# Performance work log

Hardware: AMD Instinct MI355X
Metric: run time of the kernel (lower is better)

The kernel has to match this reference:

```python
"""One inference step of a hybrid decoder layer stack (Hymba-style parallel head groups).

Each layer: x + W_o [ GLA_heads(RMSNorm(x)) ; ConformerConv_groups(RMSNorm(x)) ]  (one combined input
projection whose columns are partitioned between the two mixers, one output projection), then
x + SwiGLU(RMSNorm(x)).  A final RMSNorm ends the trunk.

Inputs:
  x_prompt   (BATCH, SEQ, D_MODEL)         new sequences, positions 0..SEQ-1
  x_sample   (DEC_BATCH, DEC_SEQ, D_MODEL) new tokens at positions PAST_LEN..PAST_LEN+DEC_SEQ-1
  state_gla  (DEPTH, DEC_BATCH, N_HEADS_A, HEAD_K, HEAD_V)  GLA recurrent matrix state
  state_conv (DEPTH, DEC_BATCH, CONV_W-1, D_CONV)           last CONV_W-1 GLU outputs (depthwise conv input)
  weights (leading DEPTH axis except norm_final)
Outputs (tuple):
  y_prompt          (BATCH, SEQ, D_MODEL)
  y_sample          (DEC_BATCH, DEC_SEQ, D_MODEL)
  new_gla_prompt    (DEPTH, BATCH, N_HEADS_A, HEAD_K, HEAD_V)
  new_conv_prompt   (DEPTH, BATCH, CONV_W-1, D_CONV)
  new_gla_sample    (DEPTH, DEC_BATCH, N_HEADS_A, HEAD_K, HEAD_V)
  new_conv_sample   (DEPTH, DEC_BATCH, CONV_W-1, D_CONV)
"""
import jax, jax.numpy as jnp
from jax import lax
import numpy as np

D_MODEL = 2048
BATCH = 4
SEQ = 2048
DEPTH = 1
DEC_BATCH = 128
DEC_SEQ = 1

D_MIX = D_MODEL
D_A = D_MIX // 2
D_CONV = D_MIX - D_A
N_HEADS_A = 4
HEAD_V = D_A // N_HEADS_A
D_K = D_A // 2
HEAD_K = D_K // N_HEADS_A
GATE_RANK = 16
GATE_NORM = 16.0
CHUNK = 16
CONV_W = 31
D_FF = ((8 * D_MODEL // 3 + 255) // 256) * 256
IN_SIZES = (D_K, D_K, D_A, GATE_RANK, D_A, 2 * D_CONV)
IN_COLS = sum(IN_SIZES)
IN_SPLITS = tuple(int(s) for s in np.cumsum(IN_SIZES)[:-1])
RMS_EPS = 1e-6
LN_EPS = 1e-5


def rmsnorm(x, g):
    xf = x.astype(jnp.float32)
    y = xf * lax.rsqrt(jnp.mean(xf * xf, axis=-1, keepdims=True) + RMS_EPS)
    return (y * g.astype(jnp.float32)).astype(x.dtype)


def layernorm(x, g, b):
    xf = x.astype(jnp.float32)
    mu = jnp.mean(xf, axis=-1, keepdims=True)
    xc = xf - mu
    y = xc * lax.rsqrt(jnp.mean(xc * xc, axis=-1, keepdims=True) + LN_EPS)
    return (y * g.astype(jnp.float32) + b.astype(jnp.float32)).astype(x.dtype)


def gla_recurrence(q, k, v, log_a, s0):
    """Per-token gated linear attention S_t = diag(a_t) S_{t-1} + k_t^T v_t, o_t = q_t S_t,
    evaluated in chunks of CHUNK tokens (exact per-token causality inside each chunk).
    q,k,log_a: (B,T,H,DK); v: (B,T,H,DV); s0: (B,H,DK,DV). Returns o (B,T,H,DV) f32, S (B,H,DK,DV) f32."""
    B, T, H, DK = q.shape
    DV = v.shape[-1]
    n = -(-T // CHUNK)
    pad = n * CHUNK - T
    padf = lambda a: jnp.pad(a.astype(jnp.float32), ((0, 0), (0, pad), (0, 0), (0, 0)))
    to_chunks = lambda a: padf(a).reshape(B, n, CHUNK, H, a.shape[-1]).transpose(1, 0, 3, 2, 4)
    qc, kc, vc, gc = to_chunks(q), to_chunks(k), to_chunks(v), to_chunks(log_a)
    causal = jnp.tril(jnp.ones((CHUNK, CHUNK), dtype=bool))[:, :, None]

    def step(S, inp):
        qi, ki, vi, gi = inp
        b = jnp.cumsum(gi, axis=-2)
        diff = b[..., :, None, :] - b[..., None, :, :]
        decay = jnp.exp(jnp.where(causal, diff, -jnp.inf))
        A = jnp.einsum('bhid,bhjd,bhijd->bhij', qi, ki, decay)
        o = jnp.einsum('bhij,bhjv->bhiv', A, vi) + jnp.einsum('bhid,bhdv->bhiv', qi * jnp.exp(b), S)
        b_last = b[..., -1:, :]
        S = jnp.exp(b_last[..., 0, :])[..., None] * S + jnp.einsum(
            'bhjd,bhjv->bhdv', ki * jnp.exp(b_last - b), vi)
        return S, o

    S, o = lax.scan(step, s0.astype(jnp.float32), (qc, kc, vc, gc))
    o = o.transpose(1, 0, 3, 2, 4).reshape(B, n * CHUNK, H, DV)[:, :T]
    return o, S


def causal_depthwise_conv(u, buf, w, b):
    """u: (B,T,C) new rows; buf: (B,CONV_W-1,C) previous rows; w: (CONV_W,C); b: (C,)."""
    full = jnp.concatenate([buf.astype(u.dtype), u], axis=1)
    y = lax.conv_general_dilated(
        full, w.astype(u.dtype)[:, None, :], window_strides=(1,), padding='VALID',
        dimension_numbers=('NWC', 'WIO', 'NWC'), feature_group_count=u.shape[-1])
    return y + b.astype(u.dtype), full[:, -(CONV_W - 1):]


def hybrid_layer(x, s_gla, s_conv, norm_mix, w_in, w_gate_up, b_gate, gla_norm,
                 conv_w, conv_b, conv_ln_g, conv_ln_b, w_out, norm_ffn, w_ffn_in, w_ffn_out):
    B, T, _ = x.shape
    h = rmsnorm(x, norm_mix)
    z = h @ w_in
    q, k, v, g_lr, g_out, u = jnp.split(z, IN_SPLITS, axis=-1)
    q = q.reshape(B, T, N_HEADS_A, HEAD_K) * (HEAD_K ** -0.5)
    k = k.reshape(B, T, N_HEADS_A, HEAD_K)
    v = v.reshape(B, T, N_HEADS_A, HEAD_V)
    gate_logit = (g_lr @ w_gate_up + b_gate).astype(jnp.float32)
    log_a = (jax.nn.log_sigmoid(gate_logit) / GATE_NORM).reshape(B, T, N_HEADS_A, HEAD_K)
    o, S_new = gla_recurrence(q, k, v, log_a, s_gla)
    o = rmsnorm(o, gla_norm) * jax.nn.silu(g_out.reshape(B, T, N_HEADS_A, HEAD_V).astype(jnp.float32))
    o_a = o.reshape(B, T, D_A).astype(x.dtype)
    ua, ug = jnp.split(u, 2, axis=-1)
    glu = ua * jax.nn.sigmoid(ug)
    c, conv_buf_new = causal_depthwise_conv(glu, s_conv, conv_w, conv_b)
    c = jax.nn.silu(layernorm(c, conv_ln_g, conv_ln_b))
    x = x + jnp.concatenate([o_a, c], axis=-1) @ w_out
    hf = rmsnorm(x, norm_ffn) @ w_ffn_in
    f_gate, f_up = jnp.split(hf, 2, axis=-1)
    x = x + (jax.nn.silu(f_gate) * f_up) @ w_ffn_out
    return x, S_new.astype(x.dtype), conv_buf_new.astype(x.dtype)


def setup_inputs(seed: int = 0) -> dict:
    key = jax.random.key(seed)
    ks = jax.random.split(key, 20)
    nrm = lambda k, shape, s: jax.random.normal(k, shape, jnp.float32) * s
    return {
        "x_prompt": nrm(ks[0], (BATCH, SEQ, D_MODEL), 1.0),
        "x_sample": nrm(ks[1], (DEC_BATCH, DEC_SEQ, D_MODEL), 1.0),
        "state_gla": nrm(ks[2], (DEPTH, DEC_BATCH, N_HEADS_A, HEAD_K, HEAD_V), 0.5),
        "state_conv": nrm(ks[3], (DEPTH, DEC_BATCH, CONV_W - 1, D_CONV), 0.5),
        "norm_mix": 1.0 + nrm(ks[4], (DEPTH, D_MODEL), 0.02),
        "w_in": nrm(ks[5], (DEPTH, D_MODEL, IN_COLS), D_MODEL ** -0.5),
        "w_gate_up": nrm(ks[6], (DEPTH, GATE_RANK, D_K), GATE_RANK ** -0.5),
        "b_gate": nrm(ks[7], (DEPTH, D_K), 0.1),
        "gla_norm": 1.0 + nrm(ks[8], (DEPTH, HEAD_V), 0.02),
        "conv_w": nrm(ks[9], (DEPTH, CONV_W, D_CONV), CONV_W ** -0.5),
        "conv_b": nrm(ks[10], (DEPTH, D_CONV), 0.01),
        "conv_ln_g": 1.0 + nrm(ks[11], (DEPTH, D_CONV), 0.02),
        "conv_ln_b": nrm(ks[12], (DEPTH, D_CONV), 0.01),
        "w_out": nrm(ks[13], (DEPTH, D_MIX, D_MODEL), D_MIX ** -0.5),
        "norm_ffn": 1.0 + nrm(ks[14], (DEPTH, D_MODEL), 0.02),
        "w_ffn_in": nrm(ks[15], (DEPTH, D_MODEL, 2 * D_FF), D_MODEL ** -0.5),
        "w_ffn_out": nrm(ks[16], (DEPTH, D_FF, D_MODEL), D_FF ** -0.5),
        "norm_final": 1.0 + nrm(ks[17], (D_MODEL,), 0.02),
    }


def reference(x_prompt, x_sample, state_gla, state_conv, norm_mix, w_in, w_gate_up, b_gate,
              gla_norm, conv_w, conv_b, conv_ln_g, conv_ln_b, w_out, norm_ffn, w_ffn_in,
              w_ffn_out, norm_final):
    yp, ys = x_prompt, x_sample
    bp = x_prompt.shape[0]
    gla_p, conv_p, gla_s, conv_s = [], [], [], []
    for l in range(DEPTH):
        params = (norm_mix[l], w_in[l], w_gate_up[l], b_gate[l], gla_norm[l], conv_w[l], conv_b[l],
                  conv_ln_g[l], conv_ln_b[l], w_out[l], norm_ffn[l], w_ffn_in[l], w_ffn_out[l])
        s0 = jnp.zeros((bp, N_HEADS_A, HEAD_K, HEAD_V), jnp.float32)
        c0 = jnp.zeros((bp, CONV_W - 1, D_CONV), x_prompt.dtype)
        yp, sp, cp = hybrid_layer(yp, s0, c0, *params)
        ys, ss, cs = hybrid_layer(ys, state_gla[l], state_conv[l], *params)
        gla_p.append(sp)
        conv_p.append(cp)
        gla_s.append(ss)
        conv_s.append(cs)
    yp = rmsnorm(yp, norm_final)
    ys = rmsnorm(ys, norm_final)
    return (yp, ys, jnp.stack(gla_p), jnp.stack(conv_p), jnp.stack(gla_s), jnp.stack(conv_s))
```

## Files before the change

### kernel.hip

```cpp
#include <hip/hip_runtime.h>
#include <cstdio>
#include <cstdint>
constexpr int PG8_DUMMY = 0;
namespace pg8 {
#define PG8_LAS __attribute__((address_space(3)))
typedef unsigned short bf16_t;
typedef short bf16x8 __attribute__((ext_vector_type(8)));
typedef float f32x4 __attribute__((ext_vector_type(4)));
typedef unsigned u32x4 __attribute__((ext_vector_type(4)));
constexpr int BM = 256, BK = 64, HALF = 128, HTB = HALF * BK * 2  , STAGE_BYTES = 8 * HTB, NXCD = 8, WGM = 8;

__host__ __device__ __forceinline__ int lds_byte(int r, int c) { const int st = (r >> 4) * 2 + (c >> 5), rr = r & 15, cc = c & 31, ob = rr * 64 + cc * 2; return st * 1024 + (ob ^ (((ob >> 9) & 1) << 5)); }
__host__ __device__ __forceinline__ void stage_rc(int b, int& R, int& C) { const int st = b / 1024, sb = b % 1024, swz = sb ^ (((sb >> 9) & 1) << 5); R = (st >> 1) * 16 + swz / 64; C = (st & 1) * 32 + (swz % 64) / 2; }
__host__ __device__ __forceinline__ int perm32(int rho) { const int n = rho >> 4, i = rho & 15; return 8 * (i >> 2) + 4 * n + (i & 3); }

struct Unit { int pm, pn, k0, nk, mode, slot; };
struct Gemm { const bf16_t* A; const bf16_t* Bt; int M, N, K; };

struct StaticOrder {
    static constexpr bool SK = false;
    int nM, nN, nwg, G, c;
    __host__ __device__ __forceinline__ void init(int M, int N, int G_, int c_) { nM = M / BM; nN = N / BM; nwg = nM * nN; G = G_; c = c_; }
    __host__ __device__ __forceinline__ bool next(int i, Unit& u) const {
        const long L = (long)i * G + c; const bool ok = L < nwg;
// ... 258 lines not shown
typedef short bf16x8 __attribute__((ext_vector_type(8)));
typedef GAS unsigned gu32;
typedef GAS unsigned long long gu64;
#define RLX_AGENT __ATOMIC_RELAXED, __HIP_MEMORY_SCOPE_AGENT
#define LDS_WAIT() asm volatile("s_waitcnt lgkmcnt(0)" ::: "memory")
#define VM_WAIT() asm volatile("s_waitcnt vmcnt(0)" ::: "memory")
__device__ __forceinline__ unsigned f2bf(float f) { unsigned u = __builtin_bit_cast(unsigned, f); return (u + 0x7fffu + ((u >> 16) & 1u)) >> 16; }
__device__ __forceinline__ unsigned pk2(float lo, float hi) { return f2bf(lo) | (f2bf(hi) << 16); }
__device__ __forceinline__ float bf2f(unsigned short b) { return __builtin_bit_cast(float, (unsigned)b << 16); }
__device__ __forceinline__ float bflo(unsigned w) { return __builtin_bit_cast(float, w << 16); }
__device__ __forceinline__ float bfhi(unsigned w) { return __builtin_bit_cast(float, w & 0xffff0000u); }
__device__ __forceinline__ float sigmoid_f(float x) { return __builtin_amdgcn_rcpf(1.0f + __expf(-x)); }
__device__ __forceinline__ float silu_f(float x) { return x * sigmoid_f(x); }
__device__ __forceinline__ float logsigmoid_f(float x) { return fminf(x, 0.f) - log1pf(__expf(-fabsf(x))); }
#define XB_TMO      128
#define XB_XCNT(j)  (256  + 64 * (j))
#define XB_XSUB(j)  (1280 + 64 * (j))
#define XB_XGEN(j)  (2304 + 64 * (j))
#define XB_TOP      3328
#define XB_TOPGEN   3392
#define XCD_BAR_WORDS 3456
#define XB_SPIN_CAP (1u << 18)

__device__ __forceinline__ unsigned xb_ld(unsigned* p)              { return __hip_atomic_load(p, __ATOMIC_RELAXED, __HIP_MEMORY_SCOPE_AGENT); }
__device__ __forceinline__ unsigned xb_add(unsigned* p, unsigned v) { return __hip_atomic_fetch_add(p, v, __ATOMIC_RELAXED, __HIP_MEMORY_SCOPE_AGENT); }
__device__ __forceinline__ unsigned xb_xcc_id() { return (unsigned)__builtin_amdgcn_s_getreg((3 << 11) | 20) & 0xFu; }
#define XB_SPIN(cond, bar) do { unsigned _sp = 0; while (cond) { __builtin_amdgcn_s_sleep(1); \
    if ((++_sp & 255u) == 0u) { if (xb_ld(&(bar)[XB_TMO])) break; if (_sp > XB_SPIN_CAP) { atomicAdd(&(bar)[XB_TMO], 1u); break; } } } } while (0)

struct XcdBarrier {
    unsigned* bar; unsigned x;
    volatile LAS unsigned* st;
};

__device__ __forceinline__ XcdBarrier xcd_barrier_post(unsigned* bar, volatile LAS unsigned* st) {
    XcdBarrier b; b.bar = bar; b.x = xb_xcc_id(); b.st = st;
    if (threadIdx.x == 0) (void)xb_add(&bar[XB_XCNT(b.x)], 1u);
    return b;
}
__device__ __forceinline__ void xcd_barrier_complete(unsigned* bar, unsigned x, unsigned& nloc, unsigned& nx) {
    const unsigned G = gridDim.x * gridDim.y * gridDim.z;
    unsigned sum, cnt, mine, sp = 0u;
    for (;;) {
        sum = 0u; cnt = 0u; mine = 0u;
#pragma unroll
        for (unsigned j = 0; j < 16; ++j) { const unsigned c = xb_ld(&bar[XB_XCNT(j)]); sum += c; cnt += (c > 0u) ? 1u : 0u; mine = (j == x) ? c : mine; }
        if (sum == G) break;
        __builtin_amdgcn_s_sleep(1);
        if ((++sp & 255u) == 0u) { if (xb_ld(&bar[XB_TMO])) break; if (sp > XB_SPIN_CAP) { atomicAdd(&bar[XB_TMO], 1u); break; } }
    }
    nloc = mine > 0u ? mine : 1u; nx = cnt > 0u ? cnt : 1u;
}

__device__ __forceinline__ void xcd_barrier(const XcdBarrier& b) {
    asm volatile("s_waitcnt vmcnt(0)" ::: "memory");
    __syncthreads();
    if (threadIdx.x == 0) {
        unsigned* bar = b.bar;
        __builtin_amdgcn_s_waitcnt(0);
        unsigned nloc = b.st[0], nx = b.st[1];
        if (nloc == 0u) { xcd_barrier_complete(bar, b.x, nloc, nx); b.st[0] = nloc; b.st[1] = nx; }
        const unsigned old = xb_add(&bar[XB_XSUB(b.x)], 1u);
        const unsigned gen = old / nloc;
        if (old + 1u == (gen + 1u) * nloc) {
            __builtin_amdgcn_fence(__ATOMIC_RELEASE, "agent");
            asm volatile("s_waitcnt vmcnt(0)" ::: "memory");
            const unsigned og = xb_add(&bar[XB_TOP], 1u);
            const unsigned tg = og / nx;
            if (og + 1u == (tg + 1u) * nx) xb_add(&bar[XB_TOPGEN], 1u);
            else XB_SPIN(xb_ld(&bar[XB_TOPGEN]) == tg, bar);
            __builtin_amdgcn_fence(__ATOMIC_ACQUIRE, "agent");
            xb_add(&bar[XB_XGEN(b.x)], 1u);
            asm volatile("s_waitcnt vmcnt(0)" ::: "memory");
        } else {
            XB_SPIN(xb_ld(&bar[XB_XGEN(b.x)]) == gen, bar);
            __builtin_amdgcn_fence(__ATOMIC_ACQUIRE, "agent");
            asm volatile("s_waitcnt vmcnt(0)" ::: "memory");
        }
    }
    __syncthreads();
}
struct Args { const float* in[18]; float* out; unsigned char* ws; int ph_lo, ph_hi; };
#define P_xp (A.in[0])
#define P_xs (A.in[1])
#define P_sgla (A.in[2])
#define P_sconv (A.in[3])
#define P_norm_mix (A.in[4])
#define P_w_in (A.in[5])
#define P_wgu (A.in[6])
#define P_bgate (A.in[7])
#define P_gla_norm (A.in[8])
#define P_conv_w (A.in[9])
#define P_conv_b (A.in[10])
#define P_ln_g (A.in[11])
#define P_ln_b (A.in[12])
#define P_w_out (A.in[13])
#define P_norm_ffn (A.in[14])
#define P_w_ffn_in (A.in[15])
#define P_w_ffn_out (A.in[16])
#define P_norm_final (A.in[17])
#define P_W1t ((bf16*)(A.ws + WS_W1))
#define P_W2t ((bf16*)(A.ws + WS_W2))
#define P_W3t ((bf16*)(A.ws + WS_W3))
#define P_W4t ((bf16*)(A.ws + WS_W4))
#define P_H ((bf16*)(A.ws + WS_H))
#define P_Z ((bf16*)(A.ws + WS_Z))
#define P_MIX ((bf16*)(A.ws + WS_MIX))
#define P_HID ((bf16*)(A.ws + WS_HID))
#define P_QT ((bf16*)(A.ws + WS_QT))
#define P_KH ((bf16*)(A.ws + WS_KH))
#define P_VT ((bf16*)(A.ws + WS_VT))
#define P_out (A.out)
#define P_O32 ((float*)((unsigned char*)A.out + DO_O32))
#define P_AM ((bf16*)((unsigned char*)A.out + DO_AM))
#define P_DCb ((float*)((unsigned char*)A.out + DO_DC))

struct Frame {
    LAS unsigned char* lds;
    volatile LAS unsigned* MISC;
    gu32* ctl;
    int tid, lane, wave, vcu, G;
};
__device__ __forceinline__ float wave_sum(float v) {
#pragma unroll
    for (int o = 1; o < 64; o <<= 1) v += __shfl_xor(v, o);
    return v;
}
__device__ __forceinline__ float dot4(f32x4 a, f32x4 b) { return (a.x * b.x + a.y * b.y) + (a.z * b.z + a.w * b.w); }

template <int MAP> __device__ __forceinline__ int srccol(int n) {
    if (MAP == 1) return n < 2048 ? n : (n < 5120 ? n + 16 : (n < 5136 ? n - 3072 : -1));
    if (MAP == 3) { const int t = n >> 8, r = n & 255; return r < 128 ? 128 * t + r : DFF + 128 * t + (r - 128); }
    return n;
}
template <int MAP> __device__ __forceinline__ void p0_transpose_item(const float* W, int K, int Nsrc, int Ndst, bf16* WT, LAS float* scr, int item, int lane) {
    const int nblk = Ndst / 32, kb = item / nblk, nb = item % nblk, k0 = 64 * kb, n0 = 32 * nb;
    const int sc = srccol<MAP>(n0 + (lane & 31));
    const float* src = W + (size_t)k0 * Nsrc + (sc >= 0 ? sc : 0);
#pragma unroll 8
    for (int i = 0; i < 32; ++i) { const int kk = 2 * i + (lane >> 5); const float v = src[(size_t)kk * Nsrc]; scr[kk * 33 + (lane & 31)] = sc >= 0 ? v : 0.f; }
    LDS_WAIT(); asm volatile("" ::: "memory");
    const int c = lane & 7;
#pragma unroll
    for (int j = 0; j < 4; ++j) { const int n = (lane >> 3) + 8 * j; const LAS float* s = scr + (8 * c) * 33 + n;
        v4u o; o.x = pk2(s[0 * 33], s[1 * 33]); o.y = pk2(s[2 * 33], s[3 * 33]); o.z = pk2(s[4 * 33], s[5 * 33]); o.w = pk2(s[6 * 33], s[7 * 33]);
        *(GAS v4u*)(WT + (size_t)(n0 + n) * K + k0 + 8 * c) = o; }
    LDS_WAIT(); asm volatile("" ::: "memory");
}
__device__ __forceinline__ void rms_row_to_bf16(const float* xrow, const float* gain, bf16* orow, int lane, const float* part = nullptr, int ns = 0, size_t pstride = 0, float* xout = nullptr) {
    const GAS f32x4* xr = (const GAS f32x4*)xrow + lane; const GAS f32x4* gr = (const GAS f32x4*)gain + lane;
    f32x4 v[8]; float s = 0.f;
#pragma unroll
    for (int j = 0; j < 8; ++j) v[j] = xr[64 * j];
    for (int k = 0; k < ns; ++k) { const GAS f32x4* pr = (const GAS f32x4*)(part + (size_t)k * pstride) + lane;
#pragma unroll
        for (int j = 0; j < 8; ++j) v[j] += pr[64 * j]; }
    if (xout) { GAS f32x4* xo = (GAS f32x4*)xout + lane;
#pragma unroll
        for (int j = 0; j < 8; ++j) xo[64 * j] = v[j]; }
#pragma unroll
    for (int j = 0; j < 8; ++j) s += dot4(v[j], v[j]);
    const float rstd = 1.0f / sqrtf(wave_sum(s) * (1.f / DM) + RMS_EPS);
    GAS v2u* o8 = (GAS v2u*)orow + lane;
#pragma unroll
    for (int j = 0; j < 8; ++j) { const f32x4 g = gr[64 * j]; v2u o; o.x = pk2(v[j].x * rstd * g.x, v[j].y * rstd * g.y); o.y = pk2(v[j].z * rstd * g.z, v[j].w * rstd * g.w); o8[64 * j] = o; }
}
__device__ __forceinline__ void rms_row_inplace(float* xrow, const float* gain, int lane, const float* part = nullptr, int ns = 0, size_t pstride = 0) {
    GAS f32x4* xr = (GAS f32x4*)xrow + lane; const GAS f32x4* gr = (const GAS f32x4*)gain + lane;
    f32x4 v[8]; float s = 0.f;
#pragma unroll
    for (int j = 0; j < 8; ++j) v[j] = xr[64 * j];
    for (int k = 0; k < ns; ++k) { const GAS f32x4* pr = (const GAS f32x4*)(part + (size_t)k * pstride) + lane;
#pragma unroll
        for (int j = 0; j < 8; ++j) v[j] += pr[64 * j]; }
#pragma unroll
    for (int j = 0; j < 8; ++j) s += dot4(v[j], v[j]);
    const float rstd = 1.0f / sqrtf(wave_sum(s) * (1.f / DM) + RMS_EPS);
#pragma unroll
    for (int j = 0; j < 8; ++j) { const f32x4 g = gr[64 * j]; xr[64 * j] = v[j] * rstd * g; }
}
__device__ __forceinline__ void p0_prologue(Frame& F, const Args& A) {
    LAS float* scr = (LAS float*)(F.lds + RING_OFF + F.wave * 16384);
    const int gw = F.vcu * NWAVES + F.wave, NGW = F.G * NWAVES;
    constexpr int I_1 = (DM / 64) * (N1P / 32), I_2 = (DM / 64) * (DM / 32), I_3 = (DM / 64) * (2 * DFF / 32), I_4 = (DFF / 64) * (DM / 32);
    constexpr int NITEMS = I_1 + I_2 + I_3 + I_4;
    for (int it = gw; it < NITEMS; it += NGW) {
        int r = it;
        if (r < I_1) { p0_transpose_item<1>(P_w_in, DM, N1, N1P, P_W1t, scr, r, F.lane); continue; } r -= I_1;
        if (r < I_2) { p0_transpose_item<0>(P_w_out, DM, DM, DM, P_W2t, scr, r, F.lane); continue; } r -= I_2;
        if (r < I_3) { p0_transpose_item<3>(P_w_ffn_in, DM, 2 * DFF, 2 * DFF, P_W3t, scr, r, F.lane); continue; } r -= I_3;
        p0_transpose_item<0>(P_w_ffn_out, DFF, DM, DM, P_W4t, scr, r, F.lane);
    }
    for (int m = gw; m < MPAD; m += NGW) {
        if (m < MR) rms_row_to_bf16(m < MP ? P_xp + (size_t)m * DM : P_xs + (size_t)(m - MP) * DM, P_norm_mix, P_H + (size_t)m * DM, F.lane);
        else { GAS v4u* o = (GAS v4u*)(P_H + (size_t)m * DM) + F.lane;
#pragma unroll
            for (int j = 0; j < 4; ++j) o[64 * j] = (v4u){0u, 0u, 0u, 0u}; }
    }
}

__device__ __forceinline__ void gla_prep_unit(Frame& F, const Args& A, int bh, int c) {
    const int tid = F.tid, b = bh >> 2, h = bh & 3, row0 = b * SEQ + c * CH;
    LAS float* GL = (LAS float*)(F.lds + RING_OFF);
    LAS float* BL = (LAS float*)(F.lds + RING_OFF + 4608);
    LAS bf16* QS = (LAS bf16*)(F.lds + RING_OFF + 8192);
    LAS bf16* KS = (LAS bf16*)(F.lds + RING_OFF + 25600);
    LAS bf16* VR = (LAS bf16*)(F.lds + RING_OFF + 43008);
    const size_t uc = (size_t)bh * NCH + c;
    const bf16* Zc = P_Z + (size_t)row0 * N1P;
    {
        v4u pq[2], pk[2], pv[4];
#pragma unroll
        for (int k = 0; k < 2; ++k) { const int p = tid + 512 * k, i = p >> 4, ch = p & 15;
            pq[k] = *(const GAS v4u*)(Zc + (size_t)i * N1P + ZQ + h * HK + 8 * ch); pk[k] = *(const GAS v4u*)(Zc + (size_t)i * N1P + ZK + h * HK + 8 * ch); }
#pragma unroll
        for (int k = 0; k < 4; ++k) { const int p = tid + 512 * k, i = p >> 5, ch = p & 31; pv[k] = *(const GAS v4u*)(Zc + (size_t)i * N1P + ZV + h * HV + 8 * ch); }
        v4u pg = (v4u){0u, 0u, 0u, 0u};
        if (tid < 128) pg = *(const GAS v4u*)(Zc + (size_t)(tid >> 1) * N1P + ZGL + 8 * (tid & 1));
#pragma unroll
        for (int k = 0; k < 2; ++k) { const int p = tid + 512 * k, i = p >> 4, ch = p & 15; *(LAS v4u*)(QS + i * 136 + 8 * ch) = pq[k]; *(LAS v4u*)(KS + i * 136 + 8 * ch) = pk[k]; }
#pragma unroll
        for (int k = 0; k < 4; ++k) { const int p = tid + 512 * k, i = p >> 5, ch = p & 31; *(LAS v4u*)(VR + i * 264 + 8 * ch) = pv[k]; }
        if (tid < 128) { LAS float* gp = GL + (tid >> 1) * 17 + 8 * (tid & 1);
            gp[0] = bflo(pg.x); gp[1] = bfhi(pg.x); gp[2] = bflo(pg.y); gp[3] = bfhi(pg.y); gp[4] = bflo(pg.z); gp[5] = bfhi(pg.z); gp[6] = bflo(pg.w); gp[7] = bfhi(pg.w); }
    }
    const int d = tid & 127, g = tid >> 7;
    float wg[16];
#pragma unroll
    for (int r = 0; r < 16; ++r) wg[r] = P_wgu[r * DK + h * HK + d];
    const float bg = P_bgate[h * HK + d];
    __syncthreads();
    float bcum[16]; float run = 0.f;
#pragma unroll
    for (int ii = 0; ii < 16; ++ii) { const int i = g * 16 + ii; float x = bg;
#pragma unroll
        for (int r = 0; r < 16; ++r) x += GL[i * 17 + r] * wg[r];
        run += logsigmoid_f(x) * (1.0f / 16.0f); bcum[ii] = run; }
    BL[g * 128 + d] = run;
    __syncthreads();
    float off = 0.f, tot = 0.f;
#pragma unroll
    for (int gg = 0; gg < 4; ++gg) { const float t = BL[gg * 128 + d]; off += (gg < g) ? t : 0.f; tot += t; }
    const float scale = 0.08838834764831845f;
    unsigned khw[8];
#pragma unroll
    for (int ii = 0; ii < 16; ++ii) { const int i = g * 16 + ii; const float bb = bcum[ii] + off;
        const float q = bf2f(QS[i * 136 + d]) * scale * __expf(bb);
        const float kv = bf2f(KS[i * 136 + d]);
        const unsigned qb = f2bf(q), ktb = f2bf(kv * __expf(-bb)), khb = f2bf(kv * __expf(tot - bb));
        QS[i * 136 + d] = (bf16)qb; KS[i * 136 + d] = (bf16)ktb;
        if (ii & 1) khw[ii >> 1] |= khb << 16; else khw[ii >> 1] = khb; }
    { GAS v4u* kp = (GAS v4u*)(P_KH + (uc * 128 + d) * 64 + g * 16);
      kp[0] = (v4u){khw[0], khw[1], khw[2], khw[3]}; kp[1] = (v4u){khw[4], khw[5], khw[6], khw[7]}; }
    if (g == 0) P_DCb[uc * 128 + d] = __expf(tot);
    { const int n = tid & 255, jh = tid >> 8; unsigned vw[16];
#pragma unroll
      for (int jj = 0; jj < 32; ++jj) { const unsigned v = VR[(32 * jh + jj) * 264 + n];
          if (jj & 1) vw[jj >> 1] |= v << 16; else vw[jj >> 1] = v; }
      GAS v4u* vp = (GAS v4u*)(P_VT + (uc * 256 + n) * 64 + 32 * jh);
#pragma unroll
      for (int k = 0; k < 4; ++k) vp[k] = (v4u){vw[4 * k], vw[4 * k + 1], vw[4 * k + 2], vw[4 * k + 3]}; }
    __syncthreads();
    {
#pragma unroll
        for (int k = 0; k < 2; ++k) { const int p = tid + 512 * k, i = p >> 4, s = (p >> 2) & 3, fq = p & 3;
            const v2u lo = *(const LAS v2u*)(QS + i * 136 + 32 * s + 4 * fq), hi = *(const LAS v2u*)(QS + i * 136 + 32 * s + 16 + 4 * fq);
            *(GAS v4u*)(P_QT + (uc * 64 + i) * 128 + 32 * s + 8 * fq) = (v4u){lo.x, lo.y, hi.x, hi.y}; }
    }
    { const int fr = F.lane & 15, fq = F.lane >> 4;
#pragma unroll
      for (int tt = 0; tt < 2; ++tt) { const int id = 2 * F.wave + tt, it = id >> 2, jt = id & 3;
          f32x4 acc = (f32x4){0.f, 0.f, 0.f, 0.f};
          if (jt <= it) {
#pragma unroll
              for (int s = 0; s < 4; ++s) { const bf16x8 a = *(const LAS bf16x8*)(KS + (jt * 16 + fr) * 136 + 32 * s + 8 * fq); const bf16x8 bq = *(const LAS bf16x8*)(QS + (it * 16 + fr) * 136 + 32 * s + 8 * fq);
                  acc = __builtin_amdgcn_mfma_f32_16x16x32_bf16(a, bq, acc, 0, 0, 0); } }
          const int i = it * 16 + fr, j0 = jt * 16 + 4 * fq;
#pragma unroll
          for (int r = 0; r < 4; ++r) if (j0 + r > i) acc[r] = 0.f;
          v2u o; o.x = pk2(acc[0], acc[1]); o.y = pk2(acc[2], acc[3]);
          *(GAS v2u*)(P_AM + (uc * 64 + i) * 64 + j0) = o; } }
    __syncthreads();
}
__device__ __forceinline__ void ln_silu_row(const LAS float* cs, const float* lng, const float* lnb, bf16* orow, int lane) {
    f32x4 x[4]; float s = 0.f;
#pragma unroll
    for (int j = 0; j < 4; ++j) { x[j] = *(const LAS f32x4*)(cs + 256 * j + 4 * lane); s += (x[j].x + x[j].y) + (x[j].z + x[j].w); }
    const float mean = wave_sum(s) * (1.f / DC_); float q = 0.f;
#pragma unroll
    for (int j = 0; j < 4; ++j) { x[j] = x[j] - mean; q += dot4(x[j], x[j]); }
    const float rstd = 1.0f / sqrtf(wave_sum(q) * (1.f / DC_) + LN_EPS);
#pragma unroll
    for (int j = 0; j < 4; ++j) { const f32x4 g = *(const GAS f32x4*)(lng + 256 * j + 4 * lane), bb = *(const GAS f32x4*)(lnb + 256 * j + 4 * lane);
        const f32x4 y = x[j] * rstd * g + bb; v2u o; o.x = pk2(silu_f(y.x), silu_f(y.y)); o.y = pk2(silu_f(y.z), silu_f(y.w));
        *(GAS v2u*)(orow + 256 * j + 4 * lane) = o; }
}
__device__ __forceinline__ void conv_prompt_unit(Frame& F, const Args& A, int b, int tb) {
    LAS float* CS = (LAS float*)(F.lds + RING_OFF);
    const int t0 = tb * 16, c = 2 * F.tid;
    f32x2 wt[31];
#pragma unroll
    for (int w = 0; w < 31; ++w) wt[w] = *(const GAS f32x2*)(P_conv_w + w * DC_ + c);
    const f32x2 bias = *(const GAS f32x2*)(P_conv_b + c);
    f32x2 acc[16];
#pragma unroll
    for (int tt = 0; tt < 16; ++tt) acc[tt] = bias;
#pragma unroll
    for (int r = 0; r < 46; ++r) { const int t = t0 - 30 + r, tc = t < 0 ? 0 : t; const bf16* zr = P_Z + (size_t)(b * SEQ + tc) * N1P;
        const unsigned ua = *(const GAS unsigned*)(zr + ZUA + c), ug = *(const GAS unsigned*)(zr + ZUG + c);
        const float m = t >= 0 ? 1.f : 0.f;
        f32x2 g; g.x = m * bflo(ua) * sigmoid_f(bflo(ug)); g.y = m * bfhi(ua) * sigmoid_f(bfhi(ug));
#pragma unroll
        for (int tt = 0; tt < 16; ++tt) { if (r - tt >= 0 && r - tt < 31) acc[tt] += g * wt[(r - tt >= 0 && r - tt < 31) ? r - tt : 0]; }
        if ((r & 3) == 3) { asm volatile("" ::: "memory"); __builtin_amdgcn_sched_barrier(0); }
    }
#pragma unroll
    for (int tt = 0; tt < 16; ++tt) *(LAS f32x2*)(CS + tt * 1024 + c) = acc[tt];
    __syncthreads();
#pragma unroll
    for (int k = 0; k < 2; ++k) { const int tt = 2 * F.wave + k; ln_silu_row(CS + tt * 1024, P_ln_g, P_ln_b, P_MIX + (size_t)(b * SEQ + t0 + tt) * DM + DA, F.lane); }
    __syncthreads();
}
__device__ __forceinline__ void conv_state_prompt_row(Frame& F, const Args& A, int b, int rr) {
    const bf16* zr = P_Z + (size_t)(b * SEQ + SEQ - 30 + rr) * N1P; float* orow = P_out + O_CP + ((size_t)b * 30 + rr) * DC_;
#pragma unroll
    for (int j = 0; j < 4; ++j) { const int c = 256 * j + 4 * F.lane; const v2u ua = *(const GAS v2u*)(zr + ZUA + c), ug = *(const GAS v2u*)(zr + ZUG + c);
        f32x4 g; g.x = bflo(ua.x) * sigmoid_f(bflo(ug.x)); g.y = bfhi(ua.x) * sigmoid_f(bfhi(ug.x)); g.z = bflo(ua.y) * sigmoid_f(bflo(ug.y)); g.w = bfhi(ua.y) * sigmoid_f(bfhi(ug.y));
        *(GAS f32x4*)(orow + c) = g; }
}
__device__ __forceinline__ void conv_sample_unit(Frame& F, const Args& A, int b) {
    LAS float* CS = (LAS float*)(F.lds + RING_OFF);
    const bf16* zr = P_Z + (size_t)(MP + b) * N1P;
    const int c = 2 * F.tid;
    f32x2 acc = *(const GAS f32x2*)(P_conv_b + c);
    f32x2 hv[30];
#pragma unroll
    for (int w = 0; w < 30; ++w) hv[w] = *(const GAS f32x2*)(P_sconv + ((size_t)b * 30 + w) * DC_ + c);
    const unsigned ua = *(const GAS unsigned*)(zr + ZUA + c), ug = *(const GAS unsigned*)(zr + ZUG + c);
#pragma unroll
    for (int w = 0; w < 30; ++w) { acc += hv[w] * *(const GAS f32x2*)(P_conv_w + w * DC_ + c); if (w >= 1) *(GAS f32x2*)(P_out + O_CS + ((size_t)b * 30 + (w - 1)) * DC_ + c) = hv[w]; }
    f32x2 gl; gl.x = bflo(ua) * sigmoid_f(bflo(ug)); gl.y = bfhi(ua) * sigmoid_f(bfhi(ug));
    acc += gl * *(const GAS f32x2*)(P_conv_w + 30 * DC_ + c);
    *(GAS f32x2*)(P_out + O_CS + ((size_t)b * 30 + 29) * DC_ + c) = gl;
    *(LAS f32x2*)(CS + c) = acc;
    __syncthreads();
    if (F.wave == 0) ln_silu_row(CS, P_ln_g, P_ln_b, P_MIX + (size_t)(MP + b) * DM + DA, F.lane);
    __syncthreads();
}
__device__ __forceinline__ void gla_sample_item(Frame& F, const Args& A, int item) {
    const int b = item >> 2, h = item & 3, tid = F.tid;
    LAS float* AD = (LAS float*)(F.lds + RING_OFF);
    LAS float* KD = AD + 128; LAS float* QD = AD + 256; LAS float* VD = AD + 384;
    LAS float* OP = AD + 640;
    const bf16* zr = P_Z + (size_t)(MP + b) * N1P;
    const int n4 = 4 * F.lane;
    const float* Sin = P_sgla + (size_t)(b * NH + h) * HK * HV; float* Sout = P_out + O_GS + (size_t)(b * NH + h) * HK * HV;
    f32x4 s[16];
#pragma unroll
    for (int dd = 0; dd < 16; ++dd) s[dd] = *(const GAS f32x4*)(Sin + (size_t)(16 * F.wave + dd) * HV + n4);
    if (tid < 128) { const int d = tid; float x = P_bgate[h * HK + d];
#pragma unroll
        for (int r = 0; r < 16; ++r) x += bf2f(zr[ZGL + r]) * P_wgu[r * DK + h * HK + d];
        AD[d] = __expf(logsigmoid_f(x) * (1.0f / 16.0f)); KD[d] = bf2f(zr[ZK + h * HK + d]); QD[d] = bf2f(zr[ZQ + h * HK + d]) * 0.08838834764831845f; }
    else if (tid < 384) { const int n = tid - 128; VD[n] = bf2f(zr[ZV + h * HV + n]); }
    __syncthreads();
    const f32x4 v4 = *(const LAS f32x4*)(VD + n4);
    f32x4 oacc = (f32x4){0.f, 0.f, 0.f, 0.f};
#pragma unroll
    for (int dd = 0; dd < 16; ++dd) { const int d = 16 * F.wave + dd;
        const f32x4 sn = s[dd] * AD[d] + v4 * KD[d]; *(GAS f32x4*)(Sout + (size_t)d * HV + n4) = sn; oacc += sn * QD[d]; }
    *(LAS f32x4*)(OP + F.wave * 256 + n4) = oacc;
    __syncthreads();
    if (F.wave == 0) { f32x4 o4 = (f32x4){0.f, 0.f, 0.f, 0.f};
#pragma unroll
        for (int w = 0; w < 8; ++w) o4 += *(const LAS f32x4*)(OP + w * 256 + n4);
        const float rstd = 1.0f / sqrtf(wave_sum(dot4(o4, o4)) * (1.f / HV) + RMS_EPS);
        const f32x4 gn = *(const GAS f32x4*)(P_gla_norm + n4); const v2u go = *(const GAS v2u*)(zr + ZGO + h * HV + n4);
        v2u o; o.x = pk2(o4.x * rstd * gn.x * silu_f(bflo(go.x)), o4.y * rstd * gn.y * silu_f(bfhi(go.x))); o.y = pk2(o4.z * rstd * gn.z * silu_f(bflo(go.y)), o4.w * rstd * gn.w * silu_f(bfhi(go.y)));
        *(GAS v2u*)(P_MIX + (size_t)(MP + b) * DM + h * HV + n4) = o; }
    __syncthreads();
}
constexpr int SQ_AM = 0, SQ_QT = 9216, SQ_KH = 26624, SQ_VT = 45056, SQ_DC = 49664, SQ_BUF = 50176, SQ_NP = 2848, SQ_LT = 384;
__device__ __forceinline__ void seq_issue(v4u (&R)[8], const bf16* AMc, const bf16* QTc, const bf16* KHc, const bf16* VTc, const float* DCc, int lt) {
#pragma unroll
    for (int k = 0; k < 8; ++k) { const int P = lt + SQ_LT * k; const bf16* src = AMc;
        if (P < 512) src = AMc + (P >> 3) * 64 + (P & 7) * 8;
        else if (P < 1536) { const int q = P - 512; src = QTc + (q >> 4) * 128 + (q & 15) * 8; }
        else if (P < 2560) { const int q = P - 1536; src = KHc + (q >> 3) * 64 + (q & 7) * 8; }
        else if (P < 2816) { const int q = P - 2560; src = VTc + (q >> 3) * 64 + (q & 7) * 8; }
        else if (P < SQ_NP) { const int q = P - 2816; src = (const bf16*)DCc + q * 8; }
        R[k] = *(const GAS v4u*)src; }
}
__device__ __forceinline__ void seq_stash(const v4u (&R)[8], LAS unsigned char* buf, int lt) {
#pragma unroll
    for (int k = 0; k < 8; ++k) { const int P = lt + SQ_LT * k; int dst = 0;
        if (P < 512) dst = SQ_AM + (P >> 3) * 144 + (P & 7) * 16;
        else if (P < 1536) { const int q = P - 512; dst = SQ_QT + (q >> 4) * 272 + (q & 15) * 16; }
        else if (P < 2560) { const int q = P - 1536; dst = SQ_KH + (q >> 3) * 144 + (q & 7) * 16; }
        else if (P < 2816) { const int q = P - 2560; dst = SQ_VT + (q >> 3) * 144 + (q & 7) * 16; }
        else { const int q = P - 2816; dst = SQ_DC + q * 16; }
        if (P < SQ_NP) *(LAS v4u*)(buf + dst) = R[k]; }
}
__device__ __forceinline__ void gla_seq_wg(Frame& F, const Args& A, int item) {
    const int bh = item >> 3, grp = item & 7, b = bh >> 2, h = bh & 3, fr = F.lane & 15, fq = F.lane >> 4;
    LAS unsigned char* lds0 = F.lds + RING_OFF;
    const bool loader = F.wave >= 2; const int lt = F.tid - 128;
    const size_t uc0 = (size_t)bh * NCH;
    const bf16* AM0 = P_AM + uc0 * 64 * 64; const bf16* QT0 = P_QT + uc0 * 64 * 128; const bf16* KH0 = P_KH + uc0 * 128 * 64; const bf16* VT0 = P_VT + uc0 * 256 * 64 + (size_t)(grp * 32) * 64; const float* DC0 = P_DCb + uc0 * 128;
    v4u RA[8], RB[8];
    f32x4 S[8];
#pragma unroll
    for (int dt = 0; dt < 8; ++dt) S[dt] = (f32x4){0.f, 0.f, 0.f, 0.f};
#define SEQ_ISSUE(R, CC) do { const size_t o_ = (size_t)(CC); seq_issue(R, AM0 + o_ * 64 * 64, QT0 + o_ * 64 * 128, KH0 + o_ * 128 * 64, VT0 + o_ * 256 * 64, DC0 + o_ * 128, lt); } while (0)
    if (loader) { SEQ_ISSUE(RA, 0); SEQ_ISSUE(RB, 1); seq_stash(RA, lds0, lt); SEQ_ISSUE(RA, 2); }
    __syncthreads();
    const int n0 = grp * 32 + 16 * F.wave;
#define SEQ_COMPUTE(CC) do { \
            const LAS unsigned char* buf = lds0 + ((CC) & 1) * SQ_BUF; \
            bf16x8 vt[2]; \
_Pragma("unroll") \
            for (int ks = 0; ks < 2; ++ks) vt[ks] = *(const LAS bf16x8*)(buf + SQ_VT + (16 * F.wave + fr) * 144 + (32 * ks + 8 * fq) * 2); \
            f32x4 o[4]; \
_Pragma("unroll") \
            for (int m = 0; m < 4; ++m) { o[m] = (f32x4){0.f, 0.f, 0.f, 0.f}; \
_Pragma("unroll") \
                for (int ks = 0; ks < 2; ++ks) { const bf16x8 a = *(const LAS bf16x8*)(buf + SQ_AM + (16 * m + fr) * 144 + (32 * ks + 8 * fq) * 2); o[m] = __builtin_amdgcn_mfma_f32_16x16x32_bf16(vt[ks], a, o[m], 0, 0, 0); } } \
            bf16x8 sb[4]; \
_Pragma("unroll") \
            for (int s = 0; s < 4; ++s) { v4u w; w.x = pk2(S[2 * s][0], S[2 * s][1]); w.y = pk2(S[2 * s][2], S[2 * s][3]); w.z = pk2(S[2 * s + 1][0], S[2 * s + 1][1]); w.w = pk2(S[2 * s + 1][2], S[2 * s + 1][3]); sb[s] = __builtin_bit_cast(bf16x8, w); } \
_Pragma("unroll") \
            for (int m = 0; m < 4; ++m) \
_Pragma("unroll") \
                for (int s = 0; s < 4; ++s) { const bf16x8 a = *(const LAS bf16x8*)(buf + SQ_QT + (16 * m + fr) * 272 + (32 * s + 8 * fq) * 2); o[m] = __builtin_amdgcn_mfma_f32_16x16x32_bf16(sb[s], a, o[m], 0, 0, 0); } \
_Pragma("unroll") \
            for (int m = 0; m < 4; ++m) *(GAS f32x4*)(P_O32 + (size_t)(b * SEQ + (CC) * CH + 16 * m + fr) * DA + h * HV + n0 + 4 * fq) = o[m]; \
_Pragma("unroll") \
            for (int dt = 0; dt < 8; ++dt) { const f32x4 dc = *(const LAS f32x4*)(buf + SQ_DC + (16 * dt + 4 * fq) * 4); S[dt] = S[dt] * dc; \
_Pragma("unroll") \
                for (int ks = 0; ks < 2; ++ks) { const bf16x8 a = *(const LAS bf16x8*)(buf + SQ_KH + (16 * dt + fr) * 144 + (32 * ks + 8 * fq) * 2); S[dt] = __builtin_amdgcn_mfma_f32_16x16x32_bf16(a, vt[ks], S[dt], 0, 0, 0); } } \
        } while (0)
#pragma unroll 1
    for (int c = 0; c < NCH; c += 2) {
        if (loader) { seq_stash(RB, lds0 + SQ_BUF, lt); if (c + 3 < NCH) SEQ_ISSUE(RB, c + 3); }
        else SEQ_COMPUTE(c);
        __syncthreads();
        if (loader) { if (c + 2 < NCH) seq_stash(RA, lds0, lt); if (c + 4 < NCH) SEQ_ISSUE(RA, c + 4); }
        else SEQ_COMPUTE(c + 1);
        __syncthreads();
    }
#undef SEQ_COMPUTE
#undef SEQ_ISSUE
    if (!loader) {
#pragma unroll
        for (int dt = 0; dt < 8; ++dt)
#pragma unroll
            for (int r = 0; r < 4; ++r) P_out[O_GP + ((size_t)bh * HK + 16 * dt + 4 * fq + r) * HV + n0 + fr] = S[dt][r];
    }
}
__device__ __forceinline__ void gla_onorm_item(Frame& F, const Args& A, int row, int h) {
    const int n4 = 4 * F.lane;
    const f32x4 o4 = *(const GAS f32x4*)(P_O32 + (size_t)row * DA + h * HV + n4);
    const float rstd = 1.0f / sqrtf(wave_sum(dot4(o4, o4)) * (1.f / HV) + RMS_EPS);
    const f32x4 gn = *(const GAS f32x4*)(P_gla_norm + n4); const v2u go = *(const GAS v2u*)(P_Z + (size_t)row * N1P + ZGO + h * HV + n4);
    v2u o; o.x = pk2(o4.x * rstd * gn.x * silu_f(bflo(go.x)), o4.y * rstd * gn.y * silu_f(bfhi(go.x))); o.y = pk2(o4.z * rstd * gn.z * silu_f(bflo(go.y)), o4.w * rstd * gn.w * silu_f(bfhi(go.y)));
    *(GAS v2u*)(P_MIX + (size_t)row * DM + h * HV + n4) = o;
}
constexpr int NKP2 = 2, NKP4 = 4;

#ifndef MK_N_LAUNCHES
#define MK_N_LAUNCHES 1
#endif
constexpr int N_PHASES = 10;
constexpr int N_LAUNCHES = MK_N_LAUNCHES;
__global__ void __launch_bounds__(NWAVES * 64, 2) hymba_fwd(Args args) {
    extern __shared__ __attribute__((aligned(16))) unsigned char lds[];
    Frame F;
    F.lds = (LAS unsigned char*)lds;
    F.MISC = (volatile LAS unsigned*)(F.lds + MISC_OFF);
    F.tid = threadIdx.x; F.lane = F.tid & 63; F.wave = __builtin_amdgcn_readfirstlane(F.tid >> 6);
    F.G = gridDim.x; { const int bx = blockIdx.x; F.vcu = (F.G % 8 == 0) ? (bx % 8) * (F.G / 8) + bx / 8 : bx; }
    const Args& A = args;
    F.ctl = (gu32*)(args.ws + WS_CTL);
    for (int u = F.tid; u < (LDS_BYTES - LDSCTL_OFF) / 4; u += NWAVES * 64) ((LAS unsigned*)(F.lds + LDSCTL_OFF))[u] = 0u;
    __syncthreads();
    XcdBarrier bar; bar.bar = (unsigned*)(F.ctl + CW_BAR); bar.x = 0; bar.st = nullptr;
    if (N_LAUNCHES == 1) bar = xcd_barrier_post((unsigned*)(F.ctl + CW_BAR), F.MISC + 8);
    const int lo = args.ph_lo, hi = args.ph_hi;
#ifndef REP_MASK
#define REP_MASK 0
#endif
#define REPS(k) (((REP_MASK >> (k)) & 1) ? 2 : 1)
#ifndef P2A_REP
#define P2A_REP 0
#endif
#ifndef P2A_MASK
#define P2A_MASK 15
#endif
#ifndef PH_MASK
#define PH_MASK 0x3ff
#endif
#define IN(k) (((PH_MASK >> (k)) & 1) && lo <= (k) && (k) < hi)
#define SEAM(k) do { if (IN(k) && IN((k) + 1)) xcd_barrier(bar); } while (0)
    const int gw = F.vcu * NWAVES + F.wave, NGW = F.G * NWAVES;

    if (IN(0)) for (int rep_ = 0; rep_ < REPS(0); ++rep_) { p0_prologue(F, A); }
    SEAM(0);
    if (IN(1)) for (int rep_ = 0; rep_ < REPS(1); ++rep_) {
        pg8::Gemm g{P_H, P_W1t, MPAD, N1P, DM}; pg8::StaticOrder S; S.init(MPAD, N1P, F.G, (int)blockIdx.x);
        pg8::EpiStoreBf16 E{P_Z, N1P};
        pg8::gemm_phase<pg8::EpiStoreBf16, pg8::StaticOrder, true, true>(F.lds + RING_OFF, g, S, E);
    }
    SEAM(1);
    if (IN(2)) for (int rep_ = 0; rep_ < REPS(2); ++rep_) {
        constexpr int U_PREP = NB * NH * NCH, U_CONVP = NB * (SEQ / 16), U_CONVS = MS, U_GLAS = MS * NH;
        for (int q_ = 0; q_ < ((P2A_REP & 1) ? 2 : 1); ++q_) if (P2A_MASK & 1) { for (int r = F.vcu; r < U_GLAS; r += F.G) gla_sample_item(F, A, r); }
        for (int q_ = 0; q_ < ((P2A_REP & 2) ? 2 : 1); ++q_) if (P2A_MASK & 2) { for (int r = F.vcu; r < U_PREP; r += F.G) gla_prep_unit(F, A, r / NCH, r % NCH); }
        for (int q_ = 0; q_ < ((P2A_REP & 4) ? 2 : 1); ++q_) if (P2A_MASK & 4) { for (int r = F.vcu; r < U_CONVP; r += F.G) conv_prompt_unit(F, A, r / (SEQ / 16), r % (SEQ / 16)); }
        { const int gw2 = F.vcu * NWAVES + F.wave; for (int r = gw2; r < NB * 30; r += F.G * NWAVES) conv_state_prompt_row(F, A, r / 30, r % 30); }
        for (int q_ = 0; q_ < ((P2A_REP & 8) ? 2 : 1); ++q_) if (P2A_MASK & 8) { for (int r = F.G - 1 - F.vcu; r < U_CONVS; r += F.G) conv_sample_unit(F, A, r); }
    }
    SEAM(2);
    if (IN(3)) for (int rep_ = 0; rep_ < REPS(3); ++rep_) {
        { const int bx = (int)blockIdx.x; if (bx < NB * NH * 8) gla_seq_wg(F, A, (bx & 7) * (NB * NH) + (bx >> 3)); }
    }
    SEAM(3);
    if (IN(4)) for (int rep_ = 0; rep_ < REPS(4); ++rep_) { for (int it = gw; it < MP * NH; it += NGW) gla_onorm_item(F, A, it >> 2, it & 3); }
    SEAM(4);
    if (IN(5)) for (int rep_ = 0; rep_ < REPS(5); ++rep_) {
        pg8::Gemm g{P_MIX, P_W2t, MPAD, DM, DM}; pg8::TailSplitOrder S; S.init_ts(MP, DM, DM, F.G, (int)blockIdx.x, NKP2);
        pg8::EpiResF32 E{P_xp, P_xs, P_out, DM, MP, MP, (float*)(A.ws + WS_SK2)};
        pg8::gemm_phase<pg8::EpiResF32, pg8::TailSplitOrder, true, true>(F.lds + RING_OFF, g, S, E);
    }
    SEAM(5);
    if (IN(6)) for (int rep_ = 0; rep_ < REPS(6); ++rep_) { for (int m = gw; m < MR; m += NGW) {
        if (m < MP) rms_row_to_bf16(P_out + (size_t)m * DM, P_norm_ffn, P_H + (size_t)m * DM, F.lane);
        else rms_row_to_bf16(P_xs + (size_t)(m - MP) * DM, P_norm_ffn, P_H + (size_t)m * DM, F.lane, (const float*)(A.ws + WS_SK2) + (size_t)(m - MP) * DM, (DM / 64) / NKP2, (size_t)128 * DM, P_out + (size_t)m * DM); } }
    SEAM(6);
    if (IN(7)) for (int rep_ = 0; rep_ < REPS(7); ++rep_) {
        pg8::Gemm g{P_H, P_W3t, MPAD, 2 * DFF, DM}; pg8::StaticOrder S; S.init(MPAD, 2 * DFF, F.G, (int)blockIdx.x);
        pg8::EpiSwiglu E{P_HID, DFF};
        pg8::gemm_phase<pg8::EpiSwiglu, pg8::StaticOrder, true, true>(F.lds + RING_OFF, g, S, E);
    }
    SEAM(7);
    if (IN(8)) for (int rep_ = 0; rep_ < REPS(8); ++rep_) {
        pg8::Gemm g{P_HID, P_W4t, MPAD, DM, DFF}; pg8::TailSplitOrder S; S.init_ts(MP, DM, DFF, F.G, (int)blockIdx.x, NKP4);
        pg8::EpiResF32 E{P_out, P_out, P_out, DM, MP, MP, (float*)(A.ws + WS_SK4)};
        pg8::gemm_phase<pg8::EpiResF32, pg8::TailSplitOrder, true, true>(F.lds + RING_OFF, g, S, E);
    }
    SEAM(8);
    if (IN(9)) for (int rep_ = 0; rep_ < REPS(9); ++rep_) { for (int m = gw; m < MR; m += NGW) {
        if (m < MP) rms_row_inplace(P_out + (size_t)m * DM, P_norm_final, F.lane);
        else rms_row_inplace(P_out + (size_t)m * DM, P_norm_final, F.lane, (const float*)(A.ws + WS_SK4) + (size_t)(m - MP) * DM, (DFF / 64) / NKP4, (size_t)128 * DM); } }
#undef IN
#undef SEAM
}

extern "C" void kernel_launch(void* const* d_in, const int* in_sizes, int n_in, void* d_out, int out_size, void* d_ws, size_t ws_size, hipStream_t stream) {
    static int grid = 0;
    if (grid == 0) {
        if (n_in != 18 || in_sizes[0] != MP * DM || (size_t)out_size != O_END || ws_size < WS_END) {
            fprintf(stderr, "kernel_launch: shape mismatch: n_in %d in0 %d out %d ws %zu (need %zu); nothing launched\n", n_in, n_in > 0 ? in_sizes[0] : -1, out_size, ws_size, (size_t)WS_END); grid = -1; return; }
        int dev = 0, cus = 0, per_cu = 0;
        if (hipGetDevice(&dev) != hipSuccess || hipDeviceGetAttribute(&cus, hipDeviceAttributeMultiprocessorCount, dev) != hipSuccess) { grid = -1; return; }
        if (hipFuncSetAttribute((const void*)hymba_fwd, hipFuncAttributeMaxDynamicSharedMemorySize, LDS_BYTES) != hipSuccess) { fprintf(stderr, "kernel_launch: hipFuncSetAttribute failed\n"); grid = -1; return; }
        if (hipOccupancyMaxActiveBlocksPerMultiprocessor(&per_cu, (const void*)hymba_fwd, NWAVES * 64, LDS_BYTES) != hipSuccess || per_cu < 1)
            fprintf(stderr, "kernel_launch: note: occupancy query reports %d workgroups per CU\n", per_cu);
        (void)hipGetLastError();
        grid = cus;
    }
    if (grid < 0) return;
    if (N_LAUNCHES == 1) { if (hipMemsetAsync((char*)d_ws + WS_CTL, 0, CTL_ZERO_BYTES, stream) != hipSuccess) return; }
    Args a{};
    for (int i = 0; i < 18; ++i) a.in[i] = (const float*)d_in[i];
    a.out = (float*)d_out; a.ws = (unsigned char*)d_ws;
    for (int li = 0; li < N_LAUNCHES; ++li) {
        a.ph_lo = (N_LAUNCHES == 1) ? 0 : li; a.ph_hi = (N_LAUNCHES == 1) ? N_PHASES : li + 1;
        hipLaunchKernelGGL(hymba_fwd, dim3(grid), dim3(NWAVES * 64), LDS_BYTES, stream, a);
        const hipError_t le = hipPeekAtLastError();
        if (le != hipSuccess) { fprintf(stderr, "kernel_launch: launch %d failed: %s\n", li, hipGetErrorName(le)); break; }
    }
}
```

Baseline: 1.065 ms.

## Redistribute sample-row norm reductions and move GLA sample items to idle workgroups

The split-K partial reductions for the decode rows in the FFN-norm and final-norm phases now give each row to a whole workgroup, with each of the 8 waves handling one 256-column slice and an LDS cross-wave reduction. Previously a single wave walked every partial for a row. Per-token GLA sample items move from phase 2 into phase 3, where they run on workgroups left idle by the sequential GLA scan. The partial-sum loops in the per-row helpers are also unrolled by two to get more loads in flight. The aim is to cut serial latency on the critical path of these phases. The cost is extra __syncthreads and an assumption that the partial counts are even. A debug EXTRA_PHASE relaunch hook is also added, but it is off by default.

```diff
diff --git a/kernel.hip b/kernel.hip
--- a/kernel.hip
+++ b/kernel.hip
@@ -434,9 +434,13 @@
     f32x4 v[8]; float s = 0.f;
 #pragma unroll
     for (int j = 0; j < 8; ++j) v[j] = xr[64 * j];
-    for (int k = 0; k < ns; ++k) { const GAS f32x4* pr = (const GAS f32x4*)(part + (size_t)k * pstride) + lane;
-#pragma unroll
-        for (int j = 0; j < 8; ++j) v[j] += pr[64 * j]; }
+    for (int k = 0; k < ns; k += 2) {
+        const GAS f32x4* pr0 = (const GAS f32x4*)(part + (size_t)k * pstride) + lane; const GAS f32x4* pr1 = (const GAS f32x4*)(part + (size_t)(k + 1) * pstride) + lane;
+        f32x4 t0[8], t1[8];
+#pragma unroll
+        for (int j = 0; j < 8; ++j) { t0[j] = pr0[64 * j]; t1[j] = pr1[64 * j]; }
+#pragma unroll
+        for (int j = 0; j < 8; ++j) v[j] += t0[j] + t1[j]; }
     if (xout) { GAS f32x4* xo = (GAS f32x4*)xout + lane;
 #pragma unroll
         for (int j = 0; j < 8; ++j) xo[64 * j] = v[j]; }
@@ -452,14 +456,39 @@
     f32x4 v[8]; float s = 0.f;
 #pragma unroll
     for (int j = 0; j < 8; ++j) v[j] = xr[64 * j];
-    for (int k = 0; k < ns; ++k) { const GAS f32x4* pr = (const GAS f32x4*)(part + (size_t)k * pstride) + lane;
-#pragma unroll
-        for (int j = 0; j < 8; ++j) v[j] += pr[64 * j]; }
+    for (int k = 0; k < ns; k += 2) {
+        const GAS f32x4* pr0 = (const GAS f32x4*)(part + (size_t)k * pstride) + lane; const GAS f32x4* pr1 = (const GAS f32x4*)(part + (size_t)(k + 1) * pstride) + lane;
+        f32x4 t0[8], t1[8];
+#pragma unroll
+        for (int j = 0; j < 8; ++j) { t0[j] = pr0[64 * j]; t1[j] = pr1[64 * j]; }
+#pragma unroll
+        for (int j = 0; j < 8; ++j) v[j] += t0[j] + t1[j]; }
 #pragma unroll
     for (int j = 0; j < 8; ++j) s += dot4(v[j], v[j]);
     const float rstd = 1.0f / sqrtf(wave_sum(s) * (1.f / DM) + RMS_EPS);
 #pragma unroll
     for (int j = 0; j < 8; ++j) { const f32x4 g = gr[64 * j]; xr[64 * j] = v[j] * rstd * g; }
+}
+template <int NS> __device__ __forceinline__ void sample_row_unit(const float* base, const float* part, size_t pstride, const float* gain, float* xout, bf16* obf, float* of32, LAS float* red, int wave, int lane) {
+    const int col = 256 * wave + 4 * lane;
+    f32x4 v = *(const GAS f32x4*)(base + col);
+    f32x4 t[NS];
+#pragma unroll
+    for (int k = 0; k < NS; ++k) t[k] = *(const GAS f32x4*)(part + (size_t)k * pstride + col);
+#pragma unroll
+    for (int k = 0; k < NS; ++k) v += t[k];
+    if (xout) *(GAS f32x4*)(xout + col) = v;
+    const float s = wave_sum(dot4(v, v));
+    if (lane == 0) red[wave] = s;
+    __syncthreads();
+    float tot = 0.f;
+#pragma unroll
+    for (int w = 0; w < 8; ++w) tot += red[w];
+    const float rstd = 1.0f / sqrtf(tot * (1.f / DM) + RMS_EPS);
+    const f32x4 g = *(const GAS f32x4*)(gain + col); const f32x4 r = v * rstd * g;
+    if (obf) { v2u o; o.x = pk2(r.x, r.y); o.y = pk2(r.z, r.w); *(GAS v2u*)(obf + col) = o; }
+    if (of32) *(GAS f32x4*)(of32 + col) = r;
+    __syncthreads();
 }
 __device__ __forceinline__ void p0_prologue(Frame& F, const Args& A) {
     LAS float* scr = (LAS float*)(F.lds + RING_OFF + F.wave * 16384);
@@ -749,6 +778,9 @@
 }
 constexpr int NKP2 = 2, NKP4 = 4;
 
+#ifdef EXTRA_PHASE
+#define MK_N_LAUNCHES 10
+#endif
 #ifndef MK_N_LAUNCHES
 #define MK_N_LAUNCHES 1
 #endif
@@ -794,8 +826,7 @@
     }
     SEAM(1);
     if (IN(2)) for (int rep_ = 0; rep_ < REPS(2); ++rep_) {
-        constexpr int U_PREP = NB * NH * NCH, U_CONVP = NB * (SEQ / 16), U_CONVS = MS, U_GLAS = MS * NH;
-        for (int q_ = 0; q_ < ((P2A_REP & 1) ? 2 : 1); ++q_) if (P2A_MASK & 1) { for (int r = F.vcu; r < U_GLAS; r += F.G) gla_sample_item(F, A, r); }
+        constexpr int U_PREP = NB * NH * NCH, U_CONVP = NB * (SEQ / 16), U_CONVS = MS;
         for (int q_ = 0; q_ < ((P2A_REP & 2) ? 2 : 1); ++q_) if (P2A_MASK & 2) { for (int r = F.vcu; r < U_PREP; r += F.G) gla_prep_unit(F, A, r / NCH, r % NCH); }
         for (int q_ = 0; q_ < ((P2A_REP & 4) ? 2 : 1); ++q_) if (P2A_MASK & 4) { for (int r = F.vcu; r < U_CONVP; r += F.G) conv_prompt_unit(F, A, r / (SEQ / 16), r % (SEQ / 16)); }
         { const int gw2 = F.vcu * NWAVES + F.wave; for (int r = gw2; r < NB * 30; r += F.G * NWAVES) conv_state_prompt_row(F, A, r / 30, r % 30); }
@@ -803,7 +834,8 @@
     }
     SEAM(2);
     if (IN(3)) for (int rep_ = 0; rep_ < REPS(3); ++rep_) {
-        { const int bx = (int)blockIdx.x; if (bx < NB * NH * 8) gla_seq_wg(F, A, (bx & 7) * (NB * NH) + (bx >> 3)); }
+        { const int bx = (int)blockIdx.x; if (bx < NB * NH * 8) gla_seq_wg(F, A, (bx & 7) * (NB * NH) + (bx >> 3));
+          else { const int nrest = F.G - NB * NH * 8; for (int r = bx - NB * NH * 8; r < MS * NH; r += nrest) gla_sample_item(F, A, r); } }
     }
     SEAM(3);
     if (IN(4)) for (int rep_ = 0; rep_ < REPS(4); ++rep_) { for (int it = gw; it < MP * NH; it += NGW) gla_onorm_item(F, A, it >> 2, it & 3); }
@@ -814,9 +846,10 @@
         pg8::gemm_phase<pg8::EpiResF32, pg8::TailSplitOrder, true, true>(F.lds + RING_OFF, g, S, E);
     }
     SEAM(5);
-    if (IN(6)) for (int rep_ = 0; rep_ < REPS(6); ++rep_) { for (int m = gw; m < MR; m += NGW) {
-        if (m < MP) rms_row_to_bf16(P_out + (size_t)m * DM, P_norm_ffn, P_H + (size_t)m * DM, F.lane);
-        else rms_row_to_bf16(P_xs + (size_t)(m - MP) * DM, P_norm_ffn, P_H + (size_t)m * DM, F.lane, (const float*)(A.ws + WS_SK2) + (size_t)(m - MP) * DM, (DM / 64) / NKP2, (size_t)128 * DM, P_out + (size_t)m * DM); } }
+    if (IN(6)) for (int rep_ = 0; rep_ < REPS(6); ++rep_) {
+        for (int r = F.vcu; r < MS; r += F.G)
+            sample_row_unit<(DM / 64) / NKP2>(P_xs + (size_t)r * DM, (const float*)(A.ws + WS_SK2) + (size_t)r * DM, (size_t)128 * DM, P_norm_ffn, P_out + (size_t)(MP + r) * DM, P_H + (size_t)(MP + r) * DM, nullptr, (LAS float*)(F.lds + RING_OFF), F.wave, F.lane);
+        for (int m = NGW - 1 - gw; m < MP; m += NGW) rms_row_to_bf16(P_out + (size_t)m * DM, P_norm_ffn, P_H + (size_t)m * DM, F.lane); }
     SEAM(6);
     if (IN(7)) for (int rep_ = 0; rep_ < REPS(7); ++rep_) {
         pg8::Gemm g{P_H, P_W3t, MPAD, 2 * DFF, DM}; pg8::StaticOrder S; S.init(MPAD, 2 * DFF, F.G, (int)blockIdx.x);
@@ -830,9 +863,10 @@
         pg8::gemm_phase<pg8::EpiResF32, pg8::TailSplitOrder, true, true>(F.lds + RING_OFF, g, S, E);
     }
     SEAM(8);
-    if (IN(9)) for (int rep_ = 0; rep_ < REPS(9); ++rep_) { for (int m = gw; m < MR; m += NGW) {
-        if (m < MP) rms_row_inplace(P_out + (size_t)m * DM, P_norm_final, F.lane);
-        else rms_row_inplace(P_out + (size_t)m * DM, P_norm_final, F.lane, (const float*)(A.ws + WS_SK4) + (size_t)(m - MP) * DM, (DFF / 64) / NKP4, (size_t)128 * DM); } }
+    if (IN(9)) for (int rep_ = 0; rep_ < REPS(9); ++rep_) {
+        for (int r = F.vcu; r < MS; r += F.G)
+            sample_row_unit<(DFF / 64) / NKP4>(P_out + (size_t)(MP + r) * DM, (const float*)(A.ws + WS_SK4) + (size_t)r * DM, (size_t)128 * DM, P_norm_final, nullptr, nullptr, P_out + (size_t)(MP + r) * DM, (LAS float*)(F.lds + RING_OFF), F.wave, F.lane);
+        for (int m = NGW - 1 - gw; m < MP; m += NGW) rms_row_inplace(P_out + (size_t)m * DM, P_norm_final, F.lane); }
 #undef IN
 #undef SEAM
 }
@@ -860,5 +894,8 @@
         hipLaunchKernelGGL(hymba_fwd, dim3(grid), dim3(NWAVES * 64), LDS_BYTES, stream, a);
         const hipError_t le = hipPeekAtLastError();
         if (le != hipSuccess) { fprintf(stderr, "kernel_launch: launch %d failed: %s\n", li, hipGetErrorName(le)); break; }
-    }
-}
+#ifdef EXTRA_PHASE
+        if (N_LAUNCHES != 1 && li == EXTRA_PHASE) hipLaunchKernelGGL(hymba_fwd, dim3(grid), dim3(NWAVES * 64), LDS_BYTES, stream, a);
+#endif
+    }
+}
```

Measured after the change: 1.019 ms. -4.4%, faster.
